# Kernel tuning notes

Hardware: AMD Instinct MI355X
Metric: run time of the kernel (lower is better)

Reference implementation:

```python
import math
import jax, jax.numpy as jnp
from jax import lax

D_MODEL = 1024
BATCH = 16
SEQ = 256
DEPTH = 2
DEC_BATCH = 2
DEC_SEQ = 2048
PAST_LEN = 512

GRID_W = 64
HEAD_DIM = 64
N_HEADS_GROUP = 4
W_GROUP = N_HEADS_GROUP * HEAD_DIM
N_MIXERS = 4
D_MIX = N_MIXERS * W_GROUP
D_FF = 4 * D_MODEL
Q_BLOCK = 128
SSD_HEADS = N_HEADS_GROUP
SSD_P = HEAD_DIM
SSD_GROUPS = 2
SSD_N = 64
SSD_CONV = 5
SSD_CHUNK = 128
SSD_XBC = W_GROUP + 2 * SSD_GROUPS * SSD_N
WIN_R = 8
WIN_C = 16
RWKV_SHIFT = 3
RWKV_DECAY_RANK = 64
RWKV_ICLR_RANK = 64
RWKV_GATE_RANK = 128
RWKV_SIZES = (W_GROUP, W_GROUP, W_GROUP, 2 * RWKV_DECAY_RANK, 2 * RWKV_ICLR_RANK, RWKV_GATE_RANK)
RWKV_COLS = 3 * W_GROUP + 2 * RWKV_DECAY_RANK + 2 * RWKV_ICLR_RANK + RWKV_GATE_RANK
RWKV_LN_EPS = 64e-5
DIFF_SUB = HEAD_DIM // 2
ROPE_THETA = 10000.0
IN_SIZES = (W_GROUP, SSD_XBC, 2 * SSD_HEADS, 3 * W_GROUP, RWKV_COLS, 3 * W_GROUP)
N_IN = W_GROUP + SSD_XBC + 2 * SSD_HEADS + 3 * W_GROUP + RWKV_COLS + 3 * W_GROUP


def split_points(sizes):
    pts, acc = [], 0
    for s in sizes[:-1]:
        acc += s
        pts.append(acc)
    return pts


def rms_norm(x, g, eps=1e-6):
    xf = x.astype(jnp.float32)
    y = xf * lax.rsqrt(jnp.mean(xf * xf, axis=-1, keepdims=True) + eps)
    return (y * g.astype(jnp.float32)).astype(x.dtype)


def dwconv_centred(x, w):
    k = w.shape[0]
    return lax.conv_general_dilated(x, w[:, None, :].astype(x.dtype), window_strides=(1,),
                                    padding=[(k // 2, k // 2)],
                                    dimension_numbers=('NWC', 'WIO', 'NWC'),
                                    feature_group_count=x.shape[-1])


def sweep_query_blocks(fn, q):
    b, L = q.shape[:2]
    nb = L // Q_BLOCK
    qb = jnp.moveaxis(q.reshape((b, nb, Q_BLOCK) + q.shape[2:]), 1, 0)
    out = jnp.moveaxis(lax.map(fn, qb), 0, 1)
    return out.reshape((b, L) + out.shape[3:])


def axial_rope(t):
    L = t.shape[1]
    pos = jnp.arange(L)
    half = DIFF_SUB // 2
    inv = 1.0 / (ROPE_THETA ** (jnp.arange(0, half, 2, dtype=jnp.float32) / half))

    def rot(u, p):
        ang = p.astype(jnp.float32)[:, None] * inv[None, :]
        cos = jnp.cos(ang)[None, :, None, None, :].astype(u.dtype)
        sin = jnp.sin(ang)[None, :, None, None, :].astype(u.dtype)
        u1, u2 = u[..., :half // 2], u[..., half // 2:]
        return jnp.concatenate([u1 * cos - u2 * sin, u2 * cos + u1 * sin], axis=-1)

    return jnp.concatenate([rot(t[..., :half], pos // GRID_W), rot(t[..., half:], pos % GRID_W)], axis=-1)


def ssd_chunked(x, dt, A, B, C, h0):
    b, L, h, p = x.shape
    n = B.shape[-1]
    Q = SSD_CHUNK
    nc = L // Q
    dtype = x.dtype
    la = (dt * A).reshape(b, nc, Q, h).transpose(0, 3, 1, 2)
    cs = jnp.cumsum(la, axis=-1)
    xdt = (x.astype(jnp.float32) * dt[..., None]).astype(dtype).reshape(b, nc, Q, h, p)
    Bc = B.reshape(b, nc, Q, h, n)
    Cc = C.reshape(b, nc, Q, h, n)
    tri = jnp.tril(jnp.ones((Q, Q), dtype=bool))
    seg = jnp.where(tri, cs[..., :, None] - cs[..., None, :], -jnp.inf)
    lmat = jnp.exp(seg).astype(dtype)
    gmat = jnp.einsum('bclhn,bcshn->bhcls', Cc, Bc) * lmat
    y_diag = jnp.einsum('bhcls,bcshp->bclhp', gmat, xdt)
    decay_to_end = jnp.exp(cs[..., -1:] - cs).astype(dtype)
    chunk_states = jnp.einsum('bclhn,bhcl,bclhp->bchpn', Bc, decay_to_end, xdt)
    chunk_decay = jnp.exp(cs[..., -1]).astype(dtype)

    def carry_step(s, inp):
        dec, st = inp
        return s * dec[..., None, None] + st, s

    final, s_in = lax.scan(carry_step, h0.astype(dtype),
                           (jnp.moveaxis(chunk_decay, 2, 0), jnp.moveaxis(chunk_states, 1, 0)))
    s_in = jnp.moveaxis(s_in, 0, 1)
    y_off = jnp.einsum('bclhn,bchpn,bhcl->bclhp', Cc, s_in, jnp.exp(cs).astype(dtype))
    return (y_diag + y_off).reshape(b, L, h, p), final


def ssd_mixer(z, xbc, dt_raw, p, h0_fwd, h0_bwd):
    b, L, _ = xbc.shape
    xbc = jax.nn.silu(dwconv_centred(xbc, p['ssd_conv_w']) + p['ssd_conv_b'])
    xs, bm, cm = jnp.split(xbc, [W_GROUP, W_GROUP + SSD_GROUPS * SSD_N], axis=-1)
    xs = xs.reshape(b, L, SSD_HEADS, SSD_P)
    rep = SSD_HEADS // SSD_GROUPS
    bm = jnp.repeat(bm.reshape(b, L, SSD_GROUPS, SSD_N), rep, axis=2)
    cm = jnp.repeat(cm.reshape(b, L, SSD_GROUPS, SSD_N), rep, axis=2)
    dt = jax.nn.softplus(dt_raw.reshape(b, L, 2, SSD_HEADS).astype(jnp.float32)
                         + p['ssd_dt_bias'].astype(jnp.float32))
    A = -jnp.exp(p['ssd_a_log'].astype(jnp.float32))
    flip = lambda t: t[:, ::-1]
    y_f, s_f = ssd_chunked(xs, dt[:, :, 0], A[0], bm, cm, h0_fwd)
    y_b, s_b = ssd_chunked(flip(xs), flip(dt[:, :, 1]), A[1], flip(bm), flip(cm), h0_bwd)
    y = y_f + flip(y_b) + p['ssd_d'][:, None] * xs
    y = y.reshape(b, L, W_GROUP) * jax.nn.silu(z)
    return rms_norm(y, p['ssd_norm_g']), jnp.stack([s_f, s_b], axis=1)


def dense_attend(q, k, v):
    scale = q.shape[-1] ** -0.5

    def block(qb):
        s = jnp.einsum('bqhd,bkhd->bhqk', qb, k).astype(jnp.float32) * scale
        return jnp.einsum('bhqk,bkhd->bqhd', jax.nn.softmax(s, axis=-1).astype(v.dtype), v)

    return sweep_query_blocks(block, q)


def nat_latent_attend(q, k, v, ck, cv, rel_bias):
    b, L, h, d = q.shape
    W = GRID_W
    R = L // W
    KR = min(WIN_R, R)
    scale = d ** -0.5
    rows = jnp.arange(R)
    cols = jnp.arange(W)
    row_idx = jnp.clip(rows - KR // 2, 0, R - KR)[:, None] + jnp.arange(KR)[None, :]
    col_start = jnp.clip(cols - WIN_C // 2, 0, W - WIN_C)
    col_ok = (cols[None, :] >= col_start[:, None]) & (cols[None, :] < col_start[:, None] + WIN_C)
    dr = row_idx - rows[:, None] + (WIN_R - 1)
    dc = jnp.clip(cols[None, :] - cols[:, None], -(WIN_C - 1), WIN_C - 1) + (WIN_C - 1)
    bias = rel_bias[:, dr[:, :, None, None], dc[None, None, :, :]]
    bias = bias.transpose(1, 3, 0, 2, 4).astype(jnp.float32)
    qg = q.reshape(b, R, W, h, d)
    kg = k.reshape(b, R, W, h, d)[:, row_idx]
    vg = v.reshape(b, R, W, h, d)[:, row_idx]
    s_lat = jnp.einsum('brqhd,brikhd->brqhik', qg, kg).astype(jnp.float32) * scale + bias
    s_lat = jnp.where(col_ok[None, None, :, None, None, :], s_lat, -jnp.inf)
    s_ctx = jnp.einsum('brqhd,bchd->brqhc', qg, ck).astype(jnp.float32) * scale
    n_lat = KR * W
    probs = jax.nn.softmax(jnp.concatenate([s_lat.reshape(b, R, W, h, n_lat), s_ctx], axis=-1), axis=-1)
    probs = probs.astype(v.dtype)
    out = (jnp.einsum('brqhik,brikhd->brqhd', probs[..., :n_lat].reshape(b, R, W, h, KR, W), vg)
           + jnp.einsum('brqhc,bchd->brqhd', probs[..., n_lat:], cv))
    return out.reshape(b, L, h, d)


def rwkv7_scan(r, w, kk, a, kt, v, s0):
    def step(S, inp):
        r_t, w_t, kk_t, a_t, kt_t, v_t = inp
        s_kk = jnp.einsum('bhvk,bhk->bhv', S, kk_t)
        S = (S * w_t[:, :, None, :] - s_kk[..., None] * (kk_t * a_t)[:, :, None, :]
             + v_t[..., None] * kt_t[:, :, None, :])
        return S, jnp.einsum('bhvk,bhk->bhv', S, r_t)

    xs = tuple(jnp.moveaxis(t, 1, 0) for t in (r, w, kk, a, kt, v))
    s_fin, ys = lax.scan(step, s0, xs)
    return jnp.moveaxis(ys, 0, 1), s_fin


def rwkv_mixer(u, p, s0_fwd, s0_bwd):
    b, L, _ = u.shape
    f32 = jnp.float32
    u = dwconv_centred(u, p['rwkv_conv_w'])
    r, k, v, w_dn, a_dn, g_dn = jnp.split(u, split_points(RWKV_SIZES), axis=-1)
    hd = lambda t: t.reshape(b, L, N_HEADS_GROUP, HEAD_DIM).astype(f32)
    kk = hd(k * p['rwkv_k_k'])
    kk = kk / jnp.maximum(jnp.sqrt(jnp.sum(kk * kk, axis=-1, keepdims=True)), 1e-12)
    w_dn = w_dn.reshape(b, L, 2, RWKV_DECAY_RANK)
    a_dn = a_dn.reshape(b, L, 2, RWKV_ICLR_RANK)
    ys, finals = [], []
    for d, s0 in enumerate((s0_fwd, s0_bwd)):
        w_log = -jax.nn.softplus(-(p['rwkv_w0'][d] + jnp.tanh(w_dn[:, :, d]) @ p['rwkv_w_up'][d])) - 0.5
        decay = jnp.exp(-jnp.exp(w_log.astype(f32)))
        a = jax.nn.sigmoid(p['rwkv_a0'][d] + a_dn[:, :, d] @ p['rwkv_a_up'][d])
        kt = k * (1 + (a - 1) * p['rwkv_k_a'])
        seqs = (hd(r), hd(decay), kk, hd(a), hd(kt), hd(v))
        if d == 1:
            seqs = tuple(t[:, ::-1] for t in seqs)
        y, s_fin = rwkv7_scan(*seqs, s0.astype(f32))
        ys.append(y if d == 0 else y[:, ::-1])
        finals.append(s_fin)
    y = ys[0] + ys[1]
    mu = jnp.mean(y, axis=-1, keepdims=True)
    var = jnp.mean(jnp.square(y - mu), axis=-1, keepdims=True)
    y = ((y - mu) * lax.rsqrt(var + RWKV_LN_EPS)
         * p['rwkv_ln_g'].reshape(N_HEADS_GROUP, HEAD_DIM).astype(f32)
         + p['rwkv_ln_b'].reshape(N_HEADS_GROUP, HEAD_DIM).astype(f32))
    bonus = jnp.sum(hd(r) * hd(k) * p['rwkv_r_k'].astype(f32), axis=-1, keepdims=True) * hd(v)
    gate = jax.nn.sigmoid(g_dn) @ p['rwkv_g_up']
    out = (y + bonus).reshape(b, L, W_GROUP).astype(u.dtype) * gate
    return out, jnp.stack(finals, axis=1).astype(u.dtype)


def diff_attend(q, k, v, lam):
    scale = DIFF_SUB ** -0.5

    def block(qb):
        s = jnp.einsum('bqhcd,bkhcd->bhcqk', qb, k).astype(jnp.float32) * scale
        pr = jax.nn.softmax(s, axis=-1)
        amap = pr[:, :, 0] - lam * pr[:, :, 1]
# ... rest of the reference not shown
```

## Files before the change

### kernel.hip

```cpp
#include <hip/hip_runtime.h>
#include <hip/hip_cooperative_groups.h>
#include <cstdint>
#include <cstdio>
namespace cg = cooperative_groups;

#ifndef PROBE_DUP
#define PROBE_DUP 0
#endif
#ifndef MK_MULTI
#define MK_MULTI 0
#endif

typedef unsigned short bf16_t;
typedef short bf16x8 __attribute__((ext_vector_type(8)));
typedef float f32x4 __attribute__((ext_vector_type(4)));
typedef float f32x2 __attribute__((ext_vector_type(2)));
typedef unsigned u32x4 __attribute__((ext_vector_type(4)));
typedef unsigned u32x2 __attribute__((ext_vector_type(2)));

constexpr int NT = 512;
constexpr int MTOK = 8192, CTXTOK = 4096;
constexpr int D = 1024, NPROJ = 3584, DFF = 4096;
constexpr int LDS_BYTES = 131072 + 256;
constexpr float LOG2E = 1.4426950408889634f;
// ... 772 lines not shown
            const float dtn = DTA[((size_t)tk * 8 + dir * 4 + h) * 2]; if (lane == 0) ((float*)(U + 4624))[n] = dtn;
            c += dtn * Ah; cs[n] = c;
            cv[n] = XBC[(size_t)tk * 512 + 384 + grp * 64 + lane]; bv[n] = XBC[(size_t)tk * 512 + 256 + grp * 64 + lane]; }
#pragma unroll
        for (int n = 0; n < 16; ++n) {
            L0[n * 72 + lane] = cv[n]; L1[n * 72 + lane] = bv[n];
            L2[n * 72 + lane] = f2bf(bf2f(cv[n]) * __expf(cs[n])); L3[n * 72 + lane] = f2bf(bf2f(bv[n]) * __expf(cs[15] - cs[n]));
            if (lane == 0) CSL[n] = cs[n]; }
        if (lane == 0) *(float*)(U + 4608) = __expf(cs[15]);
        __syncthreads();
        f32x4 gt = z4;
#pragma unroll
        for (int ks = 0; ks < 2; ++ks) gt = MFMA32(*(const u32x4*)(L1 + l15 * 72 + ks * 32 + q * 8), *(const u32x4*)(L0 + l15 * 72 + ks * 32 + q * 8), gt);
        { const float cst = CSL[l15]; float gg[4];
#pragma unroll
          for (int e = 0; e < 4; ++e) { const int i = 4 * q + e; gg[e] = (i <= l15) ? gt[e] * __expf(cst - CSL[i]) : 0.f; }
          u32x2 ga; ga.x = pack_bf16(gg[0], gg[1]); ga.y = pack_bf16(gg[2], gg[3]); *(u32x2*)(U + 2048 + lane * 8) = ga; }
#pragma unroll
        for (int ks = 0; ks < 2; ++ks) {
            const u32x2 a = *(const u32x2*)(L2 + l15 * 72 + 32 * ks + 4 * q), b = *(const u32x2*)(L2 + l15 * 72 + 32 * ks + 16 + 4 * q);
            *(u32x4*)(U + ks * 1024 + lane * 16) = (u32x4){a.x, a.y, b.x, b.y};
        }
#pragma unroll
        for (int rb = 0; rb < 4; ++rb) {
            unsigned bb[4];
#pragma unroll
            for (int j = 0; j < 4; ++j) bb[j] = (unsigned)L3[(4 * q + j) * 72 + 16 * rb + l15];
            *(u32x2*)(U + 2560 + rb * 512 + lane * 8) = (u32x2){bb[0] | (bb[1] << 16), bb[2] | (bb[3] << 16)};
        }
        __syncthreads();
    }
}

__device__ __forceinline__ void rwkv_cscan_item(const Params& P, int layer, int sidx_all, int h, unsigned char* ldsraw) {
    const int tid = phase_tid(), lane = tid & 63, w = __builtin_amdgcn_readfirstlane(tid >> 6), l15 = lane & 15, q = lane >> 4;
    const int dir = w >> 2, vq = w & 3;
    const bool isctx = sidx_all < 16;
    const int L = isctx ? 256 : 2048, sb = isctx ? sidx_all * 256 : CTXTOK + (sidx_all - 16) * 2048, nch = L / 16;
    unsigned char* ws = opaque_ws(P);
    const unsigned char* CHR = ws + WS_CHR;
    const unsigned char* Vrow = ws + WS_RWB + 2 * RWB * 2 + h * 128;
    bf16_t* Y = (bf16_t*)(ws + (dir ? WS_YRB : WS_YRF)) + h * 64 + 16 * vq + l15;
    const int b = isctx ? sidx_all : sidx_all - 16;
    const size_t sidx = ((size_t)(((b * 2 + layer) * 2 + dir) * 4 + h) * 64 + 16 * vq + l15) * 64;
    constexpr int D = 4, DSLOT = CHR_U + 2048, SLOT = 2 * DSLOT, NPC = 4, NPIECE = 2 * (CHR_U / 16 + 128);
    int pd[NPC], pr[NPC], plo[NPC]; bool pv[NPC];
#pragma unroll
    for (int k = 0; k < NPC; ++k) { const int p = tid + NT * k; pv[k] = p < NPIECE; const int d = p / 784, r = p % 784; pd[k] = d; pr[k] = r;
        plo[k] = d * DSLOT + (r < 656 ? r * 16 : CHR_U + (r - 656) * 16); }
    auto tokd = [&](int d, int n) -> int { return sb + (d ? (L - 1 - n) : n); };
    auto gl = [&](int c, u32x4 (&R)[NPC]) {
#pragma unroll
        for (int k = 0; k < NPC; ++k) if (pv[k]) {
            const int d = pd[k], r = pr[k];
            const unsigned char* src;
            if (r < 656) src = CHR + chr_unit_off((sb >> 4) + (d ? nch - 1 - c : c), h, d) + r * 16;
            else { const int vr = r - 656; src = Vrow + (size_t)tokd(d, c * 16 + (vr >> 3)) * 512 + (vr & 7) * 16; }
            R[k] = *(const u32x4*)src;
        }
    };
    auto st = [&](int slot, const u32x4 (&R)[NPC]) {
#pragma unroll
        for (int k = 0; k < NPC; ++k) if (pv[k]) *(u32x4*)(ldsraw + slot * SLOT + plo[k]) = R[k];
    };
    f32x4 Z[4];
#pragma unroll
    for (int rb = 0; rb < 4; ++rb) Z[rb] = isctx ? (f32x4){0.f, 0.f, 0.f, 0.f} : *(const f32x4*)(inp(P, 5) + sidx + 16 * rb + 4 * q);
    const f32x4 z4 = {0.f, 0.f, 0.f, 0.f};
    auto compute = [&](int c) {
        const unsigned char* U = ldsraw + (c & 1) * SLOT + dir * DSLOT;
        const u32x4 kp0 = *(const u32x4*)(U + lane * 16), kp1 = *(const u32x4*)(U + 1024 + lane * 16), rp0 = *(const u32x4*)(U + 2048 + lane * 16), rp1 = *(const u32x4*)(U + 3072 + lane * 16);
        const u32x4 su0 = *(const u32x4*)(U + 4096 + lane * 16), su1 = *(const u32x4*)(U + 5120 + lane * 16), su2 = *(const u32x4*)(U + 6144 + lane * 16), su3 = *(const u32x4*)(U + 7168 + lane * 16);
        const u32x4 ya = *(const u32x4*)(U + 8192 + lane * 16); const u32x2 mi = *(const u32x2*)(U + 9216 + lane * 8), xa = *(const u32x2*)(U + 9728 + lane * 8);
        const float* gt = (const float*)(U + 10240) + 4 * q;
        const f32x4 g0 = *(const f32x4*)gt, g1 = *(const f32x4*)(gt + 16), g2 = *(const f32x4*)(gt + 32), g3 = *(const f32x4*)(gt + 48);
        const bf16_t* vl = (const bf16_t*)(U + CHR_U) + (4 * q) * 64 + 16 * vq + l15;
        u32x2 vb; vb.x = (unsigned)vl[0] | ((unsigned)vl[64] << 16); vb.y = (unsigned)vl[128] | ((unsigned)vl[192] << 16);
        u32x4 zb0, zb1;
        zb0.x = pack_bf16(Z[0][0], Z[0][1]); zb0.y = pack_bf16(Z[0][2], Z[0][3]); zb0.z = pack_bf16(Z[1][0], Z[1][1]); zb0.w = pack_bf16(Z[1][2], Z[1][3]);
        zb1.x = pack_bf16(Z[2][0], Z[2][1]); zb1.y = pack_bf16(Z[2][2], Z[2][3]); zb1.z = pack_bf16(Z[3][0], Z[3][1]); zb1.w = pack_bf16(Z[3][2], Z[3][3]);
        f32x4 X = MFMA32(kp0, zb0, z4); X = MFMA32(kp1, zb1, X); X = MFMA16(xa, vb, X);
        u32x2 xb; xb.x = pack_bf16(X[0], X[1]); xb.y = pack_bf16(X[2], X[3]);
        const f32x4 Uv = MFMA16(mi, xb, z4);
        u32x4 uv; uv.x = pack_bf16(Uv[0], Uv[1]); uv.y = pack_bf16(Uv[2], Uv[3]); uv.z = vb.x; uv.w = vb.y;
        f32x4 Yv = MFMA32(rp0, zb0, z4); Yv = MFMA32(rp1, zb1, Yv); Yv = MFMA32(ya, uv, Yv);
        Z[0] = MFMA32(su0, uv, Z[0]) * g0; Z[1] = MFMA32(su1, uv, Z[1]) * g1; Z[2] = MFMA32(su2, uv, Z[2]) * g2; Z[3] = MFMA32(su3, uv, Z[3]) * g3;
        const int n0 = c * 16 + 4 * q;
#pragma unroll
        for (int e = 0; e < 4; ++e) Y[(size_t)tokd(dir, n0 + e) * 256] = f2bf(Yv[e]);
    };
    u32x4 R[D][NPC];
    gl(0, R[0]); st(0, R[0]);
#pragma unroll
    for (int k = 0; k < D; ++k) if (k + 1 < nch) gl(k + 1, R[k]);
    __syncthreads();
    for (int c0 = 0; c0 < nch; c0 += D) {
#pragma unroll
        for (int k = 0; k < D; ++k) {
            const int c = c0 + k;
            if (c + 1 < nch) st((c + 1) & 1, R[k]);
            if (c + 1 + D < nch) gl(c + 1 + D, R[k]);
            compute(c);
            __syncthreads();
        }
    }
    if (isctx) {
        float* So = outp(P) + O_RWKV + sidx;
#pragma unroll
        for (int rb = 0; rb < 4; ++rb) *(f32x4*)(So + 16 * rb + 4 * q) = Z[rb];
    }
}

__device__ __forceinline__ void ssd_cscan_item(const Params& P, int layer, int sidx_all, int h, unsigned char* ldsraw) {
    const int tid = phase_tid(), lane = tid & 63, w = __builtin_amdgcn_readfirstlane(tid >> 6), l15 = lane & 15, q = lane >> 4;
    const int dir = w >> 2, pq = w & 3;
    const bool isctx = sidx_all < 16;
    const int L = isctx ? 256 : 2048, sb = isctx ? sidx_all * 256 : CTXTOK + (sidx_all - 16) * 2048, nch = L / 16;
    unsigned char* ws = opaque_ws(P);
    const unsigned char* CHS = ws + WS_CHS;
    const unsigned char* Xrow = ws + WS_XBC + h * 128;
    bf16_t* Y = (bf16_t*)(ws + (dir ? WS_YSB : WS_YSF)) + h * 64 + 16 * pq + l15;
    const int b = isctx ? sidx_all : sidx_all - 16;
    const size_t sidx = ((size_t)(((b * 2 + layer) * 2 + dir) * 4 + h) * 64 + 16 * pq + l15) * 64;
    constexpr int D = 8, DSLOT = CHS_U + 2048, SLOT = 2 * DSLOT, NPC = 2, UP = CHS_U / 16, NPIECE = 2 * (UP + 128);
    int pd[NPC], pr[NPC], plo[NPC]; bool pv[NPC];
#pragma unroll
    for (int k = 0; k < NPC; ++k) { const int p = tid + NT * k; pv[k] = p < NPIECE; const int d = p / (UP + 128), r = p % (UP + 128); pd[k] = d; pr[k] = r;
        plo[k] = d * DSLOT + (r < UP ? r * 16 : CHS_U + (r - UP) * 16); }
    auto tokd = [&](int d, int n) -> int { return sb + (d ? (L - 1 - n) : n); };
    auto gl = [&](int c, u32x4 (&R)[NPC]) {
#pragma unroll
        for (int k = 0; k < NPC; ++k) if (pv[k]) {
            const int d = pd[k], r = pr[k];
            const unsigned char* src;
            if (r < UP) src = CHS + (size_t)((((sb >> 4) + (d ? nch - 1 - c : c)) * 4 + h) * 2 + d) * CHS_U + r * 16;
            else { const int vr = r - UP; src = Xrow + (size_t)tokd(d, c * 16 + (vr >> 3)) * 1024 + (vr & 7) * 16; }
            R[k] = *(const u32x4*)src;
        }
    };
    auto st = [&](int slot, const u32x4 (&R)[NPC]) {
#pragma unroll
        for (int k = 0; k < NPC; ++k) if (pv[k]) *(u32x4*)(ldsraw + slot * SLOT + plo[k]) = R[k];
    };
    f32x4 Wt[4];
#pragma unroll
    for (int rb = 0; rb < 4; ++rb) Wt[rb] = isctx ? (f32x4){0.f, 0.f, 0.f, 0.f} : *(const f32x4*)(inp(P, 2) + sidx + 16 * rb + 4 * q);
    const f32x4 z4 = {0.f, 0.f, 0.f, 0.f};
    auto compute = [&](int c) {
        const unsigned char* U = ldsraw + (c & 1) * SLOT + dir * DSLOT;
        const u32x4 cp0 = *(const u32x4*)(U + lane * 16), cp1 = *(const u32x4*)(U + 1024 + lane * 16);
        const u32x2 ga = *(const u32x2*)(U + 2048 + lane * 8), bu0 = *(const u32x2*)(U + 2560 + lane * 8), bu1 = *(const u32x2*)(U + 3072 + lane * 8), bu2 = *(const u32x2*)(U + 3584 + lane * 8), bu3 = *(const u32x2*)(U + 4096 + lane * 8);
        const float aT = *(const float*)(U + 4608);
        const f32x4 dt4 = *(const f32x4*)(U + 4624 + 16 * q);
        const bf16_t* xl = (const bf16_t*)(U + CHS_U) + (4 * q) * 64 + 16 * pq + l15;
        u32x2 xb; xb.x = pack_bf16(bf2f(xl[0]) * dt4[0], bf2f(xl[64]) * dt4[1]); xb.y = pack_bf16(bf2f(xl[128]) * dt4[2], bf2f(xl[192]) * dt4[3]);
        u32x4 wb0, wb1;
        wb0.x = pack_bf16(Wt[0][0], Wt[0][1]); wb0.y = pack_bf16(Wt[0][2], Wt[0][3]); wb0.z = pack_bf16(Wt[1][0], Wt[1][1]); wb0.w = pack_bf16(Wt[1][2], Wt[1][3]);
        wb1.x = pack_bf16(Wt[2][0], Wt[2][1]); wb1.y = pack_bf16(Wt[2][2], Wt[2][3]); wb1.z = pack_bf16(Wt[3][0], Wt[3][1]); wb1.w = pack_bf16(Wt[3][2], Wt[3][3]);
        f32x4 Yv = MFMA32(cp0, wb0, z4); Yv = MFMA32(cp1, wb1, Yv); Yv = MFMA16(ga, xb, Yv);
        Wt[0] = MFMA16(bu0, xb, Wt[0] * aT); Wt[1] = MFMA16(bu1, xb, Wt[1] * aT); Wt[2] = MFMA16(bu2, xb, Wt[2] * aT); Wt[3] = MFMA16(bu3, xb, Wt[3] * aT);
        const int n0 = c * 16 + 4 * q;
#pragma unroll
        for (int e = 0; e < 4; ++e) Y[(size_t)tokd(dir, n0 + e) * 256] = f2bf(Yv[e]);
    };
    u32x4 R[D][NPC];
    gl(0, R[0]); st(0, R[0]);
#pragma unroll
    for (int k = 0; k < D; ++k) if (k + 1 < nch) gl(k + 1, R[k]);
    __syncthreads();
    for (int c0 = 0; c0 < nch; c0 += D) {
#pragma unroll
        for (int k = 0; k < D; ++k) {
            const int c = c0 + k;
            if (c + 1 < nch) st((c + 1) & 1, R[k]);
            if (c + 1 + D < nch) gl(c + 1 + D, R[k]);
            compute(c);
            __syncthreads();
        }
    }
    if (isctx) {
        float* So = outp(P) + O_SSD + sidx;
#pragma unroll
        for (int rb = 0; rb < 4; ++rb) *(f32x4*)(So + 16 * rb + 4 * q) = Wt[rb];
    }
}

template <int MODE>
__device__ __forceinline__ void attn_item(const Params& P, int layer, int idx, unsigned char* ldsraw) {
    constexpr bool DIFF = MODE >= 2, LAT = (MODE & 1) != 0;
    const int tid = phase_tid(), lane = tid & 63, w = __builtin_amdgcn_readfirstlane(tid >> 6), l15 = lane & 15, quad = lane >> 4;
    unsigned char* ws = opaque_ws(P);
    int sidx, h, qb;
    if (LAT) { qb = idx & 15; h = (idx >> 4) & 3; sidx = idx >> 6; }
    else { qb = idx & 1; h = (idx >> 1) & 3; sidx = idx >> 3; }
    const int sb = LAT ? CTXTOK + sidx * 2048 : sidx * 256;
    const int Lseq = LAT ? 2048 : 256;
    const bf16_t* Q = (const bf16_t*)(ws + (DIFF ? WS_QD : WS_QN));
    const bf16_t* KX = (const bf16_t*)(ws + (DIFF ? WS_KD : WS_KN));
    const bf16_t* VT = (const bf16_t*)(ws + (DIFF ? WS_VTD : WS_VTN));
    const bf16_t* CK = (const bf16_t*)(ws + (DIFF ? WS_CKD : WS_CKN));
    const bf16_t* CVT = (const bf16_t*)(ws + (DIFF ? WS_CVTD : WS_CVTN));
    bf16_t* MIX = (bf16_t*)(ws + WS_HN);
    bf16_t* lds = (bf16_t*)ldsraw;
    constexpr int TS = 64 * GS;
    float* RB = (float*)(ldsraw + 4 * TS * 2);
    int base0 = 0, nlat = 0;
    if (MODE == 1) { const int r0 = 2 * qb; const int b0 = min(max(r0 - 4, 0), 24), b1 = min(max(r0 - 3, 0), 24); base0 = b0; nlat = b1 + 8 - b0;
        for (int i = tid; i < 465; i += NT) RB[i] = inp(P, 24)[((size_t)(layer * 4 + h)) * 465 + i] * LOG2E; }
    const int ntiles = (MODE == 0 || MODE == 2) ? 4 : (MODE == 1 ? 8 + nlat : 40);
    const int qt = qb * 128 + w * 16;
    const bf16_t* qp = Q + (size_t)(sb + qt + l15) * 256 + h * 64 + quad * 8;
    const bf16x8 qf0 = *(const bf16x8*)qp, qf1 = *(const bf16x8*)(qp + 32);
    const int lrow = tid >> 3, lpc = tid & 7;
// ... 57 lines not shown
                    u32x4 vf; vf.x = v0.x; vf.y = v0.y; vf.z = v1.x; vf.w = v1.y;
                    oA[db] = __builtin_amdgcn_mfma_f32_16x16x32_bf16(__builtin_bit_cast(bf16x8, vf), __builtin_bit_cast(bf16x8, pfa), oA[db], 0, 0, 0);
                    if (DIFF) oB[db] = __builtin_amdgcn_mfma_f32_16x16x32_bf16(__builtin_bit_cast(bf16x8, vf), __builtin_bit_cast(bf16x8, pfb), oB[db], 0, 0, 0);
                }
            }
        }
        if (more) sstore((i + 1) & 1);
        __syncthreads();
    }
    const float iA = 1.f / allsum_q(lA);
    bf16_t* op = MIX + (size_t)(sb + qt + l15) * 1024 + (DIFF ? 768 : 256) + h * 64 + quad * 4;
    if (!DIFF) {
#pragma unroll
        for (int db = 0; db < 4; ++db) { const f32x4 o = oA[db] * iA; u32x2 pk; pk.x = pack_bf16(o[0], o[1]); pk.y = pack_bf16(o[2], o[3]); *(u32x2*)(op + 16 * db) = pk; }
    } else {
        const float iB = 1.f / allsum_q(lB);
        float la_ = 0.f, lb_ = 0.f;
        if (lane < 32) { const float* lv = inp(P, 38) + layer * 128; la_ = lv[lane] * lv[32 + lane]; lb_ = lv[64 + lane] * lv[96 + lane]; }
        la_ = allsum64(la_); lb_ = allsum64(lb_);
        const float lam_init = layer == 0 ? 0.2f : (0.8f - 0.6f * 0.7408182206817179f);
        const float lam = __expf(la_) - __expf(lb_) + lam_init;
        f32x4 o[4]; float ssq = 0.f;
#pragma unroll
        for (int db = 0; db < 4; ++db) { o[db] = oA[db] * iA - oB[db] * (iB * lam); ssq += o[db][0] * o[db][0] + o[db][1] * o[db][1] + o[db][2] * o[db][2] + o[db][3] * o[db][3]; }
        ssq = allsum_q(ssq);
        const float rs = __builtin_amdgcn_rsqf(ssq * (1.f / 64.f) + 1e-6f) * (1.f - lam_init);
#pragma unroll
        for (int db = 0; db < 4; ++db) { const f32x4 g = *(const f32x4*)(inp(P, 39) + layer * 64 + 16 * db + quad * 4); const f32x4 r = o[db] * rs * g;
            u32x2 pk; pk.x = pack_bf16(r[0], r[1]); pk.y = pack_bf16(r[2], r[3]); *(u32x2*)(op + 16 * db) = pk; }
    }
    __syncthreads();
}

__device__ __forceinline__ void phase_mix(const Params& P, int layer, unsigned char* ldsraw, int rep = 0) {
    unsigned* ctr = (unsigned*)(opaque_ws(P) + WS_CTL) + 64 * (1 + layer + 2 * rep);
    volatile unsigned* s_item = (volatile unsigned*)(ldsraw + LDS_BYTES - 16);
    for (;;) {
        if (threadIdx.x == 0) *s_item = atomicAdd(ctr, 1u);
        __syncthreads();
        const int it = (int)*s_item;
        __syncthreads();
        if (it >= 656) break;
        if (it < 128) attn_item<3>(P, layer, it, ldsraw);
        else if (it < 136) rwkv_cscan_item(P, layer, 16 + ((it - 128) >> 2), (it - 128) & 3, ldsraw);
        else if (it < 144) ssd_cscan_item(P, layer, 16 + ((it - 136) >> 2), (it - 136) & 3, ldsraw);
        else if (it < 272) attn_item<1>(P, layer, it - 144, ldsraw);
        else if (it < 336) rwkv_cscan_item(P, layer, (it - 272) >> 2, (it - 272) & 3, ldsraw);
        else if (it < 400) ssd_cscan_item(P, layer, (it - 336) >> 2, (it - 336) & 3, ldsraw);
        else if (it < 528) attn_item<2>(P, layer, it - 400, ldsraw);
        else attn_item<0>(P, layer, it - 528, ldsraw);
    }
}

__device__ __forceinline__ void phase_post(const Params& P, int layer) {
    const int tid = phase_tid(), lane = tid & 63, w = __builtin_amdgcn_readfirstlane(tid >> 6), c4 = lane * 4, head = lane >> 4;
    unsigned char* ws = opaque_ws(P);
    const bf16_t* YSF = (const bf16_t*)(ws + WS_YSF), *YSB = (const bf16_t*)(ws + WS_YSB), *YRF = (const bf16_t*)(ws + WS_YRF), *YRB = (const bf16_t*)(ws + WS_YRB);
    const bf16_t* XBC = (const bf16_t*)(ws + WS_XBC);
    const bf16_t* ZS = (const bf16_t*)(ws + WS_ZS);
    const bf16_t* RWb = (const bf16_t*)(ws + WS_RWB);
    const float* BON = (const float*)(ws + WS_BON);
    bf16_t* MIX = (bf16_t*)(ws + WS_HN);
    const float Dh = inp(P, 20)[layer * 4 + head];
    const f32x4 ng = *(const f32x4*)(inp(P, 21) + layer * 256 + c4);
    const f32x4 lg = *(const f32x4*)(inp(P, 34) + layer * 256 + c4), lb = *(const f32x4*)(inp(P, 35) + layer * 256 + c4);
    u32x2 ysf[4], ysb[4], xs[4], zs[4], yrf[4], yrb[4], vv[4], gt[4]; float bon[4];
    const int gbase = (blockIdx.x * 8 + w) * 4;
#pragma unroll
    for (int r = 0; r < 4; ++r) { const int g = gbase + r; const size_t o = (size_t)g * 256 + c4;
        ysf[r] = *(const u32x2*)(YSF + o); ysb[r] = *(const u32x2*)(YSB + o); xs[r] = *(const u32x2*)(XBC + (size_t)g * 512 + c4); zs[r] = *(const u32x2*)(ZS + o);
        yrf[r] = *(const u32x2*)(YRF + o); yrb[r] = *(const u32x2*)(YRB + o); vv[r] = *(const u32x2*)(RWb + 2 * RWB + o); gt[r] = *(const u32x2*)(RWb + 7 * RWB + o); bon[r] = BON[(size_t)g * 4 + head]; }
    auto cvp = [&](const u32x2 u) -> f32x4 { f32x4 r; r[0] = __uint_as_float(u.x << 16); r[1] = __uint_as_float(u.x & 0xffff0000u); r[2] = __uint_as_float(u.y << 16); r[3] = __uint_as_float(u.y & 0xffff0000u); return r; };
#pragma unroll
    for (int r = 0; r < 4; ++r) {
        const int g = gbase + r;
        {
            f32x4 y = cvp(ysf[r]) + cvp(ysb[r]) + cvp(xs[r]) * Dh;
            y = y * cvp(zs[r]);
            const float ss = allsum64(y[0] * y[0] + y[1] * y[1] + y[2] * y[2] + y[3] * y[3]);
            y = y * __builtin_amdgcn_rsqf(ss * (1.f / 256.f) + 1e-6f) * ng;
            st4bf(MIX + (size_t)g * 1024 + c4, y);
        }
        {
// ... 58 lines not shown
            const unsigned og = xb_add(&bar[XB_TOP], 1u);
            const unsigned tg = og / nx;
            if (og + 1u == (tg + 1u) * nx) xb_add(&bar[XB_TOPGEN], 1u);
            else XB_SPIN(xb_ld(&bar[XB_TOPGEN]) == tg, bar);
            __builtin_amdgcn_fence(__ATOMIC_ACQUIRE, "agent");
            xb_add(&bar[XB_XGEN(b.x)], 1u);
            asm volatile("s_waitcnt vmcnt(0)" ::: "memory");
        } else {
            XB_SPIN(xb_ld(&bar[XB_XGEN(b.x)]) == gen, bar);
            __builtin_amdgcn_fence(__ATOMIC_ACQUIRE, "agent");
            asm volatile("s_waitcnt vmcnt(0)" ::: "memory");
        }
    }
    __syncthreads();
}

constexpr int NPHASE = 20;
__device__ __forceinline__ void run_phase(const Params& P, int ph, unsigned char* lds) {
    unsigned char* ws = opaque_ws(P);
    if (ph == 0) { phase_prologue(P, (float*)lds); if (PROBE_DUP == 3) { __syncthreads(); phase_prologue(P, (float*)lds); } return; }
    if (ph == 19) { phase_norm(P, 1, 1, false, true, 1, 5120, false); return; }
    const int layer = (ph - 1) / 9, sub = (ph - 1) % 9;
    PG8_LAS unsigned char* gl = (PG8_LAS unsigned char*)lds;
    const int G = gridDim.x, c = blockIdx.x;
    switch (sub) {
    case 0: if (layer == 0) phase_norm(P, 0, 0, true, false, 0, 0, true); else phase_norm(P, 1, 0, false, true, 0, 5120, true);
            if (PROBE_DUP == 13) { __syncthreads(); phase_norm(P, layer, 0, layer == 0, false, 0, 0, true); } break;
    case 1: { pg8::Gemm g{(const bf16_t*)(ws + WS_HN), (const bf16_t*)(ws + WS_WIN) + (size_t)layer * 3584 * 1024, MTOK, NPROJ, 1024, 1024};
              pg8::StaticOrder S; S.init(MTOK, NPROJ, 1, G, c); pg8::EpiBf16<0> E{(bf16_t*)(ws + WS_PROJ), NPROJ, 0};
              pg8::gemm_phase<pg8::EpiBf16<0>, pg8::StaticOrder, true, true>(gl, g, S, E);
              if (PROBE_DUP == 5) { __syncthreads(); pg8::gemm_phase<pg8::EpiBf16<0>, pg8::StaticOrder, true, true>(gl, g, S, E); } } break;
    case 2: for (int it = blockIdx.x; it < 256; it += gridDim.x) { premix_item(P, layer, it, lds); __syncthreads(); prep_item(P, layer, 2 * it, lds); prep_item(P, layer, 2 * it + 1, lds); }
            if (PROBE_DUP == 2) { __syncthreads(); for (int it = blockIdx.x; it < 256; it += gridDim.x) { premix_item(P, layer, it, lds); __syncthreads(); prep_item(P, layer, 2 * it, lds); prep_item(P, layer, 2 * it + 1, lds); } } break;
    case 3: phase_mix(P, layer, lds); if (PROBE_DUP == 1) { __syncthreads(); phase_mix(P, layer, lds, 1); } break;
    case 4: phase_post(P, layer); if (PROBE_DUP == 4) { __syncthreads(); phase_post(P, layer); } break;
    case 5: { pg8::Gemm g{(const bf16_t*)(ws + WS_HN), (const bf16_t*)(ws + WS_WOUT) + (size_t)layer * 1024 * 1024, MTOK, 1024, 1024, 512};
              pg8::StaticOrder S; S.init(MTOK, 1024, 2, G, c); pg8::EpiBf16<0> E{(bf16_t*)(ws + WS_PART), 1024, (size_t)MTOK * 1024};
              pg8::gemm_phase<pg8::EpiBf16<0>, pg8::StaticOrder, true, true>(gl, g, S, E); } break;
    case 6: phase_norm(P, layer, 1, layer == 0, true, layer, 2048, true);
            if (PROBE_DUP == 13) { __syncthreads(); phase_norm(P, layer, 1, false, false, 0, 0, true); } break;
    case 7: { pg8::Gemm g{(const bf16_t*)(ws + WS_HN), (const bf16_t*)(ws + WS_WFF1) + (size_t)layer * 4096 * 1024, MTOK, DFF, 1024, 1024};
              pg8::StaticOrder S; S.init(MTOK, DFF, 1, G, c); pg8::EpiBf16<1> E{(bf16_t*)(ws + WS_H), DFF, 0};
              pg8::gemm_phase<pg8::EpiBf16<1>, pg8::StaticOrder, true, true>(gl, g, S, E);
              if (PROBE_DUP == 5) { __syncthreads(); pg8::gemm_phase<pg8::EpiBf16<1>, pg8::StaticOrder, true, true>(gl, g, S, E); } } break;
    case 8: { pg8::Gemm g{(const bf16_t*)(ws + WS_H), (const bf16_t*)(ws + WS_WFF2) + (size_t)layer * 1024 * 4096, MTOK, 1024, 4096, 2048};
              pg8::StaticOrder S; S.init(MTOK, 1024, 2, G, c); pg8::EpiBf16<0> E{(bf16_t*)(ws + WS_PART), 1024, (size_t)MTOK * 1024};
              pg8::gemm_phase<pg8::EpiBf16<0>, pg8::StaticOrder, true, true>(gl, g, S, E); } break;
    }
}

__global__ void __launch_bounds__(NT, 2) mk_kernel(Params P) {
    extern __shared__ __attribute__((aligned(16))) unsigned char lds[];
#if MK_MULTI
    run_phase(P, P.ph_lo, lds);
#else
    volatile unsigned* xst = (volatile unsigned*)(lds + LDS_BYTES - 32);
    if (threadIdx.x == 0) { xst[0] = 0u; xst[1] = 0u; }
    __syncthreads();
    XcdBarrier xb = xcd_barrier_post((unsigned*)(opaque_ws(P) + WS_CTL) + 1024, xst);
#define PHS(k) run_phase(P, k, lds); xcd_barrier(xb); if (PROBE_DUP == 14) xcd_barrier(xb);
    PHS(0) PHS(1) PHS(2) PHS(3) PHS(4) PHS(5) PHS(6) PHS(7) PHS(8) PHS(9) PHS(10) PHS(11) PHS(12) PHS(13) PHS(14) PHS(15) PHS(16) PHS(17) PHS(18)
    run_phase(P, 19, lds);
#undef PHS
#endif
}

extern "C" void kernel_launch(void* const* d_in, const int* in_sizes, int n_in, void* d_out, int out_size, void* d_ws, size_t ws_size, hipStream_t stream) {
// ... 28 lines not shown
```

Measured before the change: 1.049 ms.

## Split chunked scans per direction with producer/consumer warp specialization

```diff
diff --git a/kernel.hip b/kernel.hip
--- a/kernel.hip
+++ b/kernel.hip
@@ -828,9 +828,9 @@
     }
 }
 
-__device__ __forceinline__ void rwkv_cscan_item(const Params& P, int layer, int sidx_all, int h, unsigned char* ldsraw) {
+__device__ __forceinline__ void rwkv_cscan_item(const Params& P, int layer, int sidx_all, int h, int dir, unsigned char* ldsraw) {
     const int tid = phase_tid(), lane = tid & 63, w = __builtin_amdgcn_readfirstlane(tid >> 6), l15 = lane & 15, q = lane >> 4;
-    const int dir = w >> 2, vq = w & 3;
+    const bool loader = w >= 4; const int vq = w & 3, ltid = tid & 255;
     const bool isctx = sidx_all < 16;
     const int L = isctx ? 256 : 2048, sb = isctx ? sidx_all * 256 : CTXTOK + (sidx_all - 16) * 2048, nch = L / 16;
     unsigned char* ws = opaque_ws(P);
@@ -839,19 +839,18 @@
     bf16_t* Y = (bf16_t*)(ws + (dir ? WS_YRB : WS_YRF)) + h * 64 + 16 * vq + l15;
     const int b = isctx ? sidx_all : sidx_all - 16;
     const size_t sidx = ((size_t)(((b * 2 + layer) * 2 + dir) * 4 + h) * 64 + 16 * vq + l15) * 64;
-    constexpr int D = 4, DSLOT = CHR_U + 2048, SLOT = 2 * DSLOT, NPC = 4, NPIECE = 2 * (CHR_U / 16 + 128);
-    int pd[NPC], pr[NPC], plo[NPC]; bool pv[NPC];
-#pragma unroll
-    for (int k = 0; k < NPC; ++k) { const int p = tid + NT * k; pv[k] = p < NPIECE; const int d = p / 784, r = p % 784; pd[k] = d; pr[k] = r;
-        plo[k] = d * DSLOT + (r < 656 ? r * 16 : CHR_U + (r - 656) * 16); }
-    auto tokd = [&](int d, int n) -> int { return sb + (d ? (L - 1 - n) : n); };
+    constexpr int D = 8, SLOT = CHR_U + 2048, NPC = 4, NPIECE = CHR_U / 16 + 128;
+    int pr[NPC], plo[NPC]; bool pv[NPC];
+#pragma unroll
+    for (int k = 0; k < NPC; ++k) { const int p = ltid + 256 * k; pv[k] = loader && p < NPIECE; pr[k] = p; plo[k] = (p < 656 ? p * 16 : CHR_U + (p - 656) * 16); }
+    auto tokd = [&](int n) -> int { return sb + (dir ? (L - 1 - n) : n); };
     auto gl = [&](int c, u32x4 (&R)[NPC]) {
 #pragma unroll
         for (int k = 0; k < NPC; ++k) if (pv[k]) {
-            const int d = pd[k], r = pr[k];
+            const int r = pr[k];
             const unsigned char* src;
-            if (r < 656) src = CHR + chr_unit_off((sb >> 4) + (d ? nch - 1 - c : c), h, d) + r * 16;
-            else { const int vr = r - 656; src = Vrow + (size_t)tokd(d, c * 16 + (vr >> 3)) * 512 + (vr & 7) * 16; }
+            if (r < 656) src = CHR + chr_unit_off((sb >> 4) + (dir ? nch - 1 - c : c), h, dir) + r * 16;
+            else { const int vr = r - 656; src = Vrow + (size_t)tokd(c * 16 + (vr >> 3)) * 512 + (vr & 7) * 16; }
             R[k] = *(const u32x4*)src;
         }
     };
@@ -859,57 +858,72 @@
 #pragma unroll
         for (int k = 0; k < NPC; ++k) if (pv[k]) *(u32x4*)(ldsraw + slot * SLOT + plo[k]) = R[k];
     };
+    struct Ops { u32x4 kp0, kp1, rp0, rp1, su0, su1, su2, su3, ya; u32x2 mi, xa, vb; f32x4 g0, g1, g2, g3; };
+    auto lds_ops = [&](int slot) -> Ops {
+        const unsigned char* U = ldsraw + slot * SLOT; Ops o;
+        o.kp0 = *(const u32x4*)(U + lane * 16); o.kp1 = *(const u32x4*)(U + 1024 + lane * 16); o.rp0 = *(const u32x4*)(U + 2048 + lane * 16); o.rp1 = *(const u32x4*)(U + 3072 + lane * 16);
+        o.su0 = *(const u32x4*)(U + 4096 + lane * 16); o.su1 = *(const u32x4*)(U + 5120 + lane * 16); o.su2 = *(const u32x4*)(U + 6144 + lane * 16); o.su3 = *(const u32x4*)(U + 7168 + lane * 16);
+        o.ya = *(const u32x4*)(U + 8192 + lane * 16); o.mi = *(const u32x2*)(U + 9216 + lane * 8); o.xa = *(const u32x2*)(U + 9728 + lane * 8);
+        const float* gt = (const float*)(U + 10240) + 4 * q;
+        o.g0 = *(const f32x4*)gt; o.g1 = *(const f32x4*)(gt + 16); o.g2 = *(const f32x4*)(gt + 32); o.g3 = *(const f32x4*)(gt + 48);
+        const bf16_t* vl = (const bf16_t*)(U + CHR_U) + (4 * q) * 64 + 16 * vq + l15;
+        o.vb.x = (unsigned)vl[0] | ((unsigned)vl[64] << 16); o.vb.y = (unsigned)vl[128] | ((unsigned)vl[192] << 16);
+        return o;
+    };
     f32x4 Z[4];
 #pragma unroll
-    for (int rb = 0; rb < 4; ++rb) Z[rb] = isctx ? (f32x4){0.f, 0.f, 0.f, 0.f} : *(const f32x4*)(inp(P, 5) + sidx + 16 * rb + 4 * q);
+    for (int rb = 0; rb < 4; ++rb) Z[rb] = (isctx || loader) ? (f32x4){0.f, 0.f, 0.f, 0.f} : *(const f32x4*)(inp(P, 5) + sidx + 16 * rb + 4 * q);
     const f32x4 z4 = {0.f, 0.f, 0.f, 0.f};
-    auto compute = [&](int c) {
-        const unsigned char* U = ldsraw + (c & 1) * SLOT + dir * DSLOT;
-        const u32x4 kp0 = *(const u32x4*)(U + lane * 16), kp1 = *(const u32x4*)(U + 1024 + lane * 16), rp0 = *(const u32x4*)(U + 2048 + lane * 16), rp1 = *(const u32x4*)(U + 3072 + lane * 16);
-        const u32x4 su0 = *(const u32x4*)(U + 4096 + lane * 16), su1 = *(const u32x4*)(U + 5120 + lane * 16), su2 = *(const u32x4*)(U + 6144 + lane * 16), su3 = *(const u32x4*)(U + 7168 + lane * 16);
-        const u32x4 ya = *(const u32x4*)(U + 8192 + lane * 16); const u32x2 mi = *(const u32x2*)(U + 9216 + lane * 8), xa = *(const u32x2*)(U + 9728 + lane * 8);
-        const float* gt = (const float*)(U + 10240) + 4 * q;
-        const f32x4 g0 = *(const f32x4*)gt, g1 = *(const f32x4*)(gt + 16), g2 = *(const f32x4*)(gt + 32), g3 = *(const f32x4*)(gt + 48);
-        const bf16_t* vl = (const bf16_t*)(U + CHR_U) + (4 * q) * 64 + 16 * vq + l15;
-        u32x2 vb; vb.x = (unsigned)vl[0] | ((unsigned)vl[64] << 16); vb.y = (unsigned)vl[128] | ((unsigned)vl[192] << 16);
+    auto compute = [&](int c, const Ops& o) {
         u32x4 zb0, zb1;
         zb0.x = pack_bf16(Z[0][0], Z[0][1]); zb0.y = pack_bf16(Z[0][2], Z[0][3]); zb0.z = pack_bf16(Z[1][0], Z[1][1]); zb0.w = pack_bf16(Z[1][2], Z[1][3]);
         zb1.x = pack_bf16(Z[2][0], Z[2][1]); zb1.y = pack_bf16(Z[2][2], Z[2][3]); zb1.z = pack_bf16(Z[3][0], Z[3][1]); zb1.w = pack_bf16(Z[3][2], Z[3][3]);
-        f32x4 X = MFMA32(kp0, zb0, z4); X = MFMA32(kp1, zb1, X); X = MFMA16(xa, vb, X);
+        f32x4 X = MFMA16(o.xa, o.vb, z4); X = MFMA32(o.kp0, zb0, X); X = MFMA32(o.kp1, zb1, X);
         u32x2 xb; xb.x = pack_bf16(X[0], X[1]); xb.y = pack_bf16(X[2], X[3]);
-        const f32x4 Uv = MFMA16(mi, xb, z4);
-        u32x4 uv; uv.x = pack_bf16(Uv[0], Uv[1]); uv.y = pack_bf16(Uv[2], Uv[3]); uv.z = vb.x; uv.w = vb.y;
-        f32x4 Yv = MFMA32(rp0, zb0, z4); Yv = MFMA32(rp1, zb1, Yv); Yv = MFMA32(ya, uv, Yv);
-        Z[0] = MFMA32(su0, uv, Z[0]) * g0; Z[1] = MFMA32(su1, uv, Z[1]) * g1; Z[2] = MFMA32(su2, uv, Z[2]) * g2; Z[3] = MFMA32(su3, uv, Z[3]) * g3;
+        const f32x4 Uv = MFMA16(o.mi, xb, z4);
+        u32x4 uv; uv.x = pack_bf16(Uv[0], Uv[1]); uv.y = pack_bf16(Uv[2], Uv[3]); uv.z = o.vb.x; uv.w = o.vb.y;
+        Z[0] = MFMA32(o.su0, uv, Z[0]) * o.g0; Z[1] = MFMA32(o.su1, uv, Z[1]) * o.g1; Z[2] = MFMA32(o.su2, uv, Z[2]) * o.g2; Z[3] = MFMA32(o.su3, uv, Z[3]) * o.g3;
+        f32x4 Yv = MFMA32(o.rp0, zb0, z4); Yv = MFMA32(o.rp1, zb1, Yv); Yv = MFMA32(o.ya, uv, Yv);
         const int n0 = c * 16 + 4 * q;
 #pragma unroll
-        for (int e = 0; e < 4; ++e) Y[(size_t)tokd(dir, n0 + e) * 256] = f2bf(Yv[e]);
+        for (int e = 0; e < 4; ++e) Y[(size_t)tokd(n0 + e) * 256] = f2bf(Yv[e]);
     };
-    u32x4 R[D][NPC];
-    gl(0, R[0]); st(0, R[0]);
-#pragma unroll
-    for (int k = 0; k < D; ++k) if (k + 1 < nch) gl(k + 1, R[k]);
-    __syncthreads();
-    for (int c0 = 0; c0 < nch; c0 += D) {
-#pragma unroll
-        for (int k = 0; k < D; ++k) {
-            const int c = c0 + k;
-            if (c + 1 < nch) st((c + 1) & 1, R[k]);
-            if (c + 1 + D < nch) gl(c + 1 + D, R[k]);
-            compute(c);
+    if (loader) {
+        u32x4 R[D][NPC];
+        gl(0, R[0]); gl(1, R[1]); st(0, R[0]); st(1, R[1]);
+#pragma unroll
+        for (int k = 0; k < D; ++k) if (k + 2 < nch) gl(k + 2, R[k]);
+        __syncthreads();
+        for (int c0 = 0; c0 < nch; c0 += D) {
+#pragma unroll
+            for (int k = 0; k < D; ++k) {
+                const int c = c0 + k;
+                if (c + 2 < nch) st((c + 2) % 3, R[k]);
+                if (c + 2 + D < nch) gl(c + 2 + D, R[k]);
+                __syncthreads();
+            }
+        }
+    } else {
+        __syncthreads();
+        Ops cur = lds_ops(0);
+        for (int c = 0; c < nch; ++c) {
+            Ops nxt = cur;
+            if (c + 1 < nch) nxt = lds_ops((c + 1) % 3);
+            compute(c, cur);
+            cur = nxt;
             __syncthreads();
         }
     }
-    if (isctx) {
+    if (isctx && !loader) {
         float* So = outp(P) + O_RWKV + sidx;
 #pragma unroll
         for (int rb = 0; rb < 4; ++rb) *(f32x4*)(So + 16 * rb + 4 * q) = Z[rb];
     }
 }
 
-__device__ __forceinline__ void ssd_cscan_item(const Params& P, int layer, int sidx_all, int h, unsigned char* ldsraw) {
+__device__ __forceinline__ void ssd_cscan_item(const Params& P, int layer, int sidx_all, int h, int dir, unsigned char* ldsraw) {
     const int tid = phase_tid(), lane = tid & 63, w = __builtin_amdgcn_readfirstlane(tid >> 6), l15 = lane & 15, q = lane >> 4;
-    const int dir = w >> 2, pq = w & 3;
+    const bool loader = w >= 4; const int pq = w & 3, ltid = tid & 255;
     const bool isctx = sidx_all < 16;
     const int L = isctx ? 256 : 2048, sb = isctx ? sidx_all * 256 : CTXTOK + (sidx_all - 16) * 2048, nch = L / 16;
     unsigned char* ws = opaque_ws(P);
@@ -918,19 +932,18 @@
     bf16_t* Y = (bf16_t*)(ws + (dir ? WS_YSB : WS_YSF)) + h * 64 + 16 * pq + l15;
     const int b = isctx ? sidx_all : sidx_all - 16;
     const size_t sidx = ((size_t)(((b * 2 + layer) * 2 + dir) * 4 + h) * 64 + 16 * pq + l15) * 64;
-    constexpr int D = 8, DSLOT = CHS_U + 2048, SLOT = 2 * DSLOT, NPC = 2, UP = CHS_U / 16, NPIECE = 2 * (UP + 128);
-    int pd[NPC], pr[NPC], plo[NPC]; bool pv[NPC];
-#pragma unroll
-    for (int k = 0; k < NPC; ++k) { const int p = tid + NT * k; pv[k] = p < NPIECE; const int d = p / (UP + 128), r = p % (UP + 128); pd[k] = d; pr[k] = r;
-        plo[k] = d * DSLOT + (r < UP ? r * 16 : CHS_U + (r - UP) * 16); }
-    auto tokd = [&](int d, int n) -> int { return sb + (d ? (L - 1 - n) : n); };
+    constexpr int D = 8, SLOT = CHS_U + 2048, NPC = 2, UP = CHS_U / 16, NPIECE = UP + 128;
+    int pr[NPC], plo[NPC]; bool pv[NPC];
+#pragma unroll
+    for (int k = 0; k < NPC; ++k) { const int p = ltid + 256 * k; pv[k] = loader && p < NPIECE; pr[k] = p; plo[k] = (p < UP ? p * 16 : CHS_U + (p - UP) * 16); }
+    auto tokd = [&](int n) -> int { return sb + (dir ? (L - 1 - n) : n); };
     auto gl = [&](int c, u32x4 (&R)[NPC]) {
 #pragma unroll
         for (int k = 0; k < NPC; ++k) if (pv[k]) {
-            const int d = pd[k], r = pr[k];
+            const int r = pr[k];
             const unsigned char* src;
-            if (r < UP) src = CHS + (size_t)((((sb >> 4) + (d ? nch - 1 - c : c)) * 4 + h) * 2 + d) * CHS_U + r * 16;
-            else { const int vr = r - UP; src = Xrow + (size_t)tokd(d, c * 16 + (vr >> 3)) * 1024 + (vr & 7) * 16; }
+            if (r < UP) src = CHS + (size_t)((((sb >> 4) + (dir ? nch - 1 - c : c)) * 4 + h) * 2 + dir) * CHS_U + r * 16;
+            else { const int vr = r - UP; src = Xrow + (size_t)tokd(c * 16 + (vr >> 3)) * 1024 + (vr & 7) * 16; }
             R[k] = *(const u32x4*)src;
         }
     };
@@ -938,43 +951,58 @@
 #pragma unroll
         for (int k = 0; k < NPC; ++k) if (pv[k]) *(u32x4*)(ldsraw + slot * SLOT + plo[k]) = R[k];
     };
-    f32x4 Wt[4];
-#pragma unroll
-    for (int rb = 0; rb < 4; ++rb) Wt[rb] = isctx ? (f32x4){0.f, 0.f, 0.f, 0.f} : *(const f32x4*)(inp(P, 2) + sidx + 16 * rb + 4 * q);
-    const f32x4 z4 = {0.f, 0.f, 0.f, 0.f};
-    auto compute = [&](int c) {
-        const unsigned char* U = ldsraw + (c & 1) * SLOT + dir * DSLOT;
-        const u32x4 cp0 = *(const u32x4*)(U + lane * 16), cp1 = *(const u32x4*)(U + 1024 + lane * 16);
-        const u32x2 ga = *(const u32x2*)(U + 2048 + lane * 8), bu0 = *(const u32x2*)(U + 2560 + lane * 8), bu1 = *(const u32x2*)(U + 3072 + lane * 8), bu2 = *(const u32x2*)(U + 3584 + lane * 8), bu3 = *(const u32x2*)(U + 4096 + lane * 8);
-        const float aT = *(const float*)(U + 4608);
+    struct Ops { u32x4 cp0, cp1; u32x2 ga, bu0, bu1, bu2, bu3, xb; float aT; };
+    auto lds_ops = [&](int slot) -> Ops {
+        const unsigned char* U = ldsraw + slot * SLOT; Ops o;
+        o.cp0 = *(const u32x4*)(U + lane * 16); o.cp1 = *(const u32x4*)(U + 1024 + lane * 16);
+        o.ga = *(const u32x2*)(U + 2048 + lane * 8); o.bu0 = *(const u32x2*)(U + 2560 + lane * 8); o.bu1 = *(const u32x2*)(U + 3072 + lane * 8); o.bu2 = *(const u32x2*)(U + 3584 + lane * 8); o.bu3 = *(const u32x2*)(U + 4096 + lane * 8);
+        o.aT = *(const float*)(U + 4608);
         const f32x4 dt4 = *(const f32x4*)(U + 4624 + 16 * q);
         const bf16_t* xl = (const bf16_t*)(U + CHS_U) + (4 * q) * 64 + 16 * pq + l15;
-        u32x2 xb; xb.x = pack_bf16(bf2f(xl[0]) * dt4[0], bf2f(xl[64]) * dt4[1]); xb.y = pack_bf16(bf2f(xl[128]) * dt4[2], bf2f(xl[192]) * dt4[3]);
+        o.xb.x = pack_bf16(bf2f(xl[0]) * dt4[0], bf2f(xl[64]) * dt4[1]); o.xb.y = pack_bf16(bf2f(xl[128]) * dt4[2], bf2f(xl[192]) * dt4[3]);
+        return o;
+    };
+    f32x4 Wt[4];
+#pragma unroll
+    for (int rb = 0; rb < 4; ++rb) Wt[rb] = (isctx || loader) ? (f32x4){0.f, 0.f, 0.f, 0.f} : *(const f32x4*)(inp(P, 2) + sidx + 16 * rb + 4 * q);
+    const f32x4 z4 = {0.f, 0.f, 0.f, 0.f};
+    auto compute = [&](int c, const Ops& o) {
         u32x4 wb0, wb1;
         wb0.x = pack_bf16(Wt[0][0], Wt[0][1]); wb0.y = pack_bf16(Wt[0][2], Wt[0][3]); wb0.z = pack_bf16(Wt[1][0], Wt[1][1]); wb0.w = pack_bf16(Wt[1][2], Wt[1][3]);
         wb1.x = pack_bf16(Wt[2][0], Wt[2][1]); wb1.y = pack_bf16(Wt[2][2], Wt[2][3]); wb1.z = pack_bf16(Wt[3][0], Wt[3][1]); wb1.w = pack_bf16(Wt[3][2], Wt[3][3]);
-        f32x4 Yv = MFMA32(cp0, wb0, z4); Yv = MFMA32(cp1, wb1, Yv); Yv = MFMA16(ga, xb, Yv);
-        Wt[0] = MFMA16(bu0, xb, Wt[0] * aT); Wt[1] = MFMA16(bu1, xb, Wt[1] * aT); Wt[2] = MFMA16(bu2, xb, Wt[2] * aT); Wt[3] = MFMA16(bu3, xb, Wt[3] * aT);
+        Wt[0] = MFMA16(o.bu0, o.xb, Wt[0] * o.aT); Wt[1] = MFMA16(o.bu1, o.xb, Wt[1] * o.aT); Wt[2] = MFMA16(o.bu2, o.xb, Wt[2] * o.aT); Wt[3] = MFMA16(o.bu3, o.xb, Wt[3] * o.aT);
+        f32x4 Yv = MFMA16(o.ga, o.xb, z4); Yv = MFMA32(o.cp0, wb0, Yv); Yv = MFMA32(o.cp1, wb1, Yv);
         const int n0 = c * 16 + 4 * q;
 #pragma unroll
-        for (int e = 0; e < 4; ++e) Y[(size_t)tokd(dir, n0 + e) * 256] = f2bf(Yv[e]);
+        for (int e = 0; e < 4; ++e) Y[(size_t)tokd(n0 + e) * 256] = f2bf(Yv[e]);
     };
-    u32x4 R[D][NPC];
-    gl(0, R[0]); st(0, R[0]);
-#pragma unroll
-    for (int k = 0; k < D; ++k) if (k + 1 < nch) gl(k + 1, R[k]);
-    __syncthreads();
-    for (int c0 = 0; c0 < nch; c0 += D) {
-#pragma unroll
-        for (int k = 0; k < D; ++k) {
-            const int c = c0 + k;
-            if (c + 1 < nch) st((c + 1) & 1, R[k]);
-            if (c + 1 + D < nch) gl(c + 1 + D, R[k]);
-            compute(c);
+    if (loader) {
+        u32x4 R[D][NPC];
+        gl(0, R[0]); gl(1, R[1]); st(0, R[0]); st(1, R[1]);
+#pragma unroll
+        for (int k = 0; k < D; ++k) if (k + 2 < nch) gl(k + 2, R[k]);
+        __syncthreads();
+        for (int c0 = 0; c0 < nch; c0 += D) {
+#pragma unroll
+            for (int k = 0; k < D; ++k) {
+                const int c = c0 + k;
+                if (c + 2 < nch) st((c + 2) % 3, R[k]);
+                if (c + 2 + D < nch) gl(c + 2 + D, R[k]);
+                __syncthreads();
+            }
+        }
+    } else {
+        __syncthreads();
+        Ops cur = lds_ops(0);
+        for (int c = 0; c < nch; ++c) {
+            Ops nxt = cur;
+            if (c + 1 < nch) nxt = lds_ops((c + 1) % 3);
+            compute(c, cur);
+            cur = nxt;
             __syncthreads();
         }
     }
-    if (isctx) {
+    if (isctx && !loader) {
         float* So = outp(P) + O_SSD + sidx;
 #pragma unroll
         for (int rb = 0; rb < 4; ++rb) *(f32x4*)(So + 16 * rb + 4 * q) = Wt[rb];
@@ -1098,7 +1126,7 @@
     __syncthreads();
 }
 
-__device__ __forceinline__ void phase_mix(const Params& P, int layer, unsigned char* ldsraw, int rep = 0) {
+__device__ __forceinline__ void phase_mix(const Params& P, int layer, unsigned char* ldsraw, int rep = 0, int mask = 0xff) {
     unsigned* ctr = (unsigned*)(opaque_ws(P) + WS_CTL) + 64 * (1 + layer + 2 * rep);
     volatile unsigned* s_item = (volatile unsigned*)(ldsraw + LDS_BYTES - 16);
     for (;;) {
@@ -1106,15 +1134,15 @@
         __syncthreads();
         const int it = (int)*s_item;
         __syncthreads();
-        if (it >= 656) break;
-        if (it < 128) attn_item<3>(P, layer, it, ldsraw);
-        else if (it < 136) rwkv_cscan_item(P, layer, 16 + ((it - 128) >> 2), (it - 128) & 3, ldsraw);
-        else if (it < 144) ssd_cscan_item(P, layer, 16 + ((it - 136) >> 2), (it - 136) & 3, ldsraw);
-        else if (it < 272) attn_item<1>(P, layer, it - 144, ldsraw);
-        else if (it < 336) rwkv_cscan_item(P, layer, (it - 272) >> 2, (it - 272) & 3, ldsraw);
-        else if (it < 400) ssd_cscan_item(P, layer, (it - 336) >> 2, (it - 336) & 3, ldsraw);
-        else if (it < 528) attn_item<2>(P, layer, it - 400, ldsraw);
-        else attn_item<0>(P, layer, it - 528, ldsraw);
+        if (it >= 800) break;
+        if (it < 16) { const int v = it; rwkv_cscan_item(P, layer, 16 + (v >> 3), (v >> 1) & 3, v & 1, ldsraw); }
+        else if (it < 32) { const int v = it - 16; ssd_cscan_item(P, layer, 16 + (v >> 3), (v >> 1) & 3, v & 1, ldsraw); }
+        else if (it < 160) attn_item<3>(P, layer, it - 32, ldsraw);
+        else if (it < 288) attn_item<1>(P, layer, it - 160, ldsraw);
+        else if (it < 416) { const int v = it - 288; rwkv_cscan_item(P, layer, v >> 3, (v >> 1) & 3, v & 1, ldsraw); }
+        else if (it < 544) { const int v = it - 416; ssd_cscan_item(P, layer, v >> 3, (v >> 1) & 3, v & 1, ldsraw); }
+        else if (it < 672) attn_item<2>(P, layer, it - 544, ldsraw);
+        else attn_item<0>(P, layer, it - 672, ldsraw);
     }
 }
 
@@ -1239,7 +1267,9 @@
               if (PROBE_DUP == 5) { __syncthreads(); pg8::gemm_phase<pg8::EpiBf16<0>, pg8::StaticOrder, true, true>(gl, g, S, E); } } break;
     case 2: for (int it = blockIdx.x; it < 256; it += gridDim.x) { premix_item(P, layer, it, lds); __syncthreads(); prep_item(P, layer, 2 * it, lds); prep_item(P, layer, 2 * it + 1, lds); }
             if (PROBE_DUP == 2) { __syncthreads(); for (int it = blockIdx.x; it < 256; it += gridDim.x) { premix_item(P, layer, it, lds); __syncthreads(); prep_item(P, layer, 2 * it, lds); prep_item(P, layer, 2 * it + 1, lds); } } break;
-    case 3: phase_mix(P, layer, lds); if (PROBE_DUP == 1) { __syncthreads(); phase_mix(P, layer, lds, 1); } break;
+    case 3: phase_mix(P, layer, lds); if (PROBE_DUP == 1) { __syncthreads(); phase_mix(P, layer, lds, 1); }
+            if (PROBE_DUP >= 20 && PROBE_DUP <= 24) { __syncthreads(); phase_mix(P, layer, lds, 1, PROBE_DUP == 20 ? 0x01 : PROBE_DUP == 21 ? 0x02 : PROBE_DUP == 22 ? 0x04 : PROBE_DUP == 23 ? 0x08 : 0xF0); }
+            if (PROBE_DUP == 25) { __syncthreads(); phase_mix(P, layer, lds, 1, 0x00); } if (PROBE_DUP == 26) { __syncthreads(); phase_mix(P, layer, lds, 1, 0x09); } break;
     case 4: phase_post(P, layer); if (PROBE_DUP == 4) { __syncthreads(); phase_post(P, layer); } break;
     case 5: { pg8::Gemm g{(const bf16_t*)(ws + WS_HN), (const bf16_t*)(ws + WS_WOUT) + (size_t)layer * 1024 * 1024, MTOK, 1024, 1024, 512};
               pg8::StaticOrder S; S.init(MTOK, 1024, 2, G, c); pg8::EpiBf16<0> E{(bf16_t*)(ws + WS_PART), 1024, (size_t)MTOK * 1024};
```

After: 1.000 ms. -4.6%, faster.
